# Optimization experiments

Measured on AMD Instinct MI355X. Metric: run time of the kernel, lower is better.

The kernel has to match this reference:

```python
"""Two-layer hybrid decoder trunk: parallel causal multi-scale pooling mixer + multi-head latent attention,
merged by per-channel sigmoid gates (Griffin-style), followed by a dense SwiGLU FFN. 16 learned meta tokens
are prepended before layer 0 and dropped from the output.

Inputs:  x (BATCH, SEQ, D_MODEL) float32 plus learned parameters (per-layer tensors stacked on a leading DEPTH axis).
Output:  (BATCH, SEQ, D_MODEL).
"""
import jax, jax.numpy as jnp
from jax import lax

D_MODEL = 1024
BATCH = 16
SEQ = 2048
DEPTH = 2

N_META = 16
POOL_WINDOWS = (2, 4, 8, 16)
POOL_GROUP = 128
POOL_WIDTH = POOL_GROUP * len(POOL_WINDOWS)
N_HEADS = 16
QK_NOPE = 64
QK_ROPE = 32
V_DIM = 64
Q_RANK = 256
KV_RANK = 128
QK_DIM = QK_NOPE + QK_ROPE
ATT_WIDTH = N_HEADS * V_DIM
SM_SCALE = QK_DIM ** -0.5
ROPE_THETA = 10000.0
Q_BLOCK = 128
D_FF = -(-8 * D_MODEL // (3 * 256)) * 256
NORM_EPS = 1e-6
MASK_VALUE = -1e30
D_IN = POOL_WIDTH + Q_RANK + KV_RANK + QK_ROPE + 2 * D_MODEL
IN_OFFSETS = (POOL_WIDTH,
              POOL_WIDTH + Q_RANK,
              POOL_WIDTH + Q_RANK + KV_RANK,
              POOL_WIDTH + Q_RANK + KV_RANK + QK_ROPE,
              POOL_WIDTH + Q_RANK + KV_RANK + QK_ROPE + D_MODEL)


def rmsnorm(x, g):
    xf = x.astype(jnp.float32)
    y = xf * lax.rsqrt(jnp.mean(xf * xf, axis=-1, keepdims=True) + NORM_EPS)
    return (y * g.astype(jnp.float32)).astype(x.dtype)


def rope_tables(length):
    inv = 1.0 / (ROPE_THETA ** (jnp.arange(0, QK_ROPE, 2, dtype=jnp.float32) / QK_ROPE))
    ang = jnp.arange(length, dtype=jnp.float32)[:, None] * inv[None, :]
    return jnp.cos(ang), jnp.sin(ang)


def apply_rope(x, cos, sin):
    xf = x.astype(jnp.float32)
    x1, x2 = jnp.split(xf, 2, axis=-1)
    out = jnp.concatenate([x1 * cos - x2 * sin, x1 * sin + x2 * cos], axis=-1)
    return out.astype(x.dtype)


def pool_mixer(u, pool_w, pool_scale):
    B, L, _ = u.shape
    cs = jnp.cumsum(u.astype(jnp.float32), axis=1)
    cs0 = jnp.concatenate([jnp.zeros((B, 1, POOL_WIDTH), jnp.float32), cs], axis=1)
    t = jnp.arange(L, dtype=jnp.float32)[:, None]
    groups = []
    for g, w in enumerate(POOL_WINDOWS):
        c = cs0[:, :, g * POOL_GROUP:(g + 1) * POOL_GROUP]
        prev = jnp.pad(c[:, :L + 1 - w], ((0, 0), (w, 0), (0, 0)))
        wsum = (c - prev)[:, 1:]
        count = jnp.minimum(t + 1.0, float(w))
        ug = u[:, :, g * POOL_GROUP:(g + 1) * POOL_GROUP].astype(jnp.float32)
        groups.append(wsum / count - ug)
    y = jnp.stack(groups, axis=2).astype(u.dtype)
    y = jnp.einsum('blgc,gcd->blgd', y, pool_w).reshape(B, L, POOL_WIDTH)
    return y * pool_scale


def mla_attention(q_nope, q_rope, k_nope, k_rope, v):
    L = q_nope.shape[1]
    outs = []
    for start in range(0, L, Q_BLOCK):
        end = min(start + Q_BLOCK, L)
        s = (jnp.einsum('bqhd,bkhd->bhqk', q_nope[:, start:end], k_nope[:, :end])
             + jnp.einsum('bqhr,bkr->bhqk', q_rope[:, start:end], k_rope[:, :end]))
        s = s.astype(jnp.float32) * SM_SCALE
        mask = jnp.arange(end)[None, :] <= jnp.arange(start, end)[:, None]
        s = jnp.where(mask[None, None], s, MASK_VALUE)
        p = jax.nn.softmax(s, axis=-1).astype(v.dtype)
        outs.append(jnp.einsum('bhqk,bkhd->bqhd', p, v[:, :end]))
    return jnp.concatenate(outs, axis=1)


def hybrid_layer(h, cos, sin, g_mix, w_in, pool_w, pool_scale, q_norm_g, kv_norm_g, w_uq, w_ukv,
                 w_pa, w_pb, w_o, g_ffn, w_gate, w_up, w_down):
    B, L, _ = h.shape
    hn = rmsnorm(h, g_mix)
    z = hn @ w_in
    u, c_q, c_kv, k_rope, gate_a, gate_b = jnp.split(z, IN_OFFSETS, axis=-1)
    a = pool_mixer(u, pool_w, pool_scale)
    q = (rmsnorm(c_q, q_norm_g) @ w_uq).reshape(B, L, N_HEADS, QK_DIM)
    q_nope, q_rope = q[..., :QK_NOPE], q[..., QK_NOPE:]
    q_rope = apply_rope(q_rope, cos[:, None, :], sin[:, None, :])
    kv = (rmsnorm(c_kv, kv_norm_g) @ w_ukv).reshape(B, L, N_HEADS, QK_NOPE + V_DIM)
    k_nope, v = kv[..., :QK_NOPE], kv[..., QK_NOPE:]
    k_rope = apply_rope(k_rope, cos, sin)
    b = mla_attention(q_nope, q_rope, k_nope, k_rope, v).reshape(B, L, ATT_WIDTH)
    merged = jax.nn.sigmoid(gate_a) * (a @ w_pa) + jax.nn.sigmoid(gate_b) * (b @ w_pb)
    h = h + merged @ w_o
    hn = rmsnorm(h, g_ffn)
    h = h + (jax.nn.silu(hn @ w_gate) * (hn @ w_up)) @ w_down
    return h


def setup_inputs(seed: int = 0) -> dict:
    key = jax.random.key(seed)
    ks = jax.random.split(key, 20)

    def w(k, shape, fan_in):
        return jax.random.normal(k, shape, jnp.float32) * (fan_in ** -0.5)

    def gain(k, shape):
        return 1.0 + 0.05 * jax.random.normal(k, shape, jnp.float32)

    return {
        "x": jax.random.normal(ks[0], (BATCH, SEQ, D_MODEL), jnp.float32),
        "meta_tokens": jax.random.normal(ks[1], (N_META, D_MODEL), jnp.float32),
        "norm_mix_g": gain(ks[2], (DEPTH, D_MODEL)),
        "w_in": w(ks[3], (DEPTH, D_MODEL, D_IN), D_MODEL),
        "pool_w": w(ks[4], (DEPTH, len(POOL_WINDOWS), POOL_GROUP, POOL_GROUP), POOL_GROUP),
        "pool_scale": gain(ks[5], (DEPTH, POOL_WIDTH)),
        "q_norm_g": gain(ks[6], (DEPTH, Q_RANK)),
        "kv_norm_g": gain(ks[7], (DEPTH, KV_RANK)),
        "w_uq": w(ks[8], (DEPTH, Q_RANK, N_HEADS * QK_DIM), Q_RANK),
        "w_ukv": w(ks[9], (DEPTH, KV_RANK, N_HEADS * (QK_NOPE + V_DIM)), KV_RANK),
        "w_pa": w(ks[10], (DEPTH, POOL_WIDTH, D_MODEL), POOL_WIDTH),
        "w_pb": w(ks[11], (DEPTH, ATT_WIDTH, D_MODEL), ATT_WIDTH),
        "w_o": w(ks[12], (DEPTH, D_MODEL, D_MODEL), D_MODEL),
        "norm_ffn_g": gain(ks[13], (DEPTH, D_MODEL)),
        "w_gate": w(ks[14], (DEPTH, D_MODEL, D_FF), D_MODEL),
        "w_up": w(ks[15], (DEPTH, D_MODEL, D_FF), D_MODEL),
        "w_down": w(ks[16], (DEPTH, D_FF, D_MODEL), D_FF),
        "final_norm_g": gain(ks[17], (D_MODEL,)),
    }


def reference(x, meta_tokens, norm_mix_g, w_in, pool_w, pool_scale, q_norm_g, kv_norm_g, w_uq, w_ukv,
              w_pa, w_pb, w_o, norm_ffn_g, w_gate, w_up, w_down, final_norm_g):
    B = x.shape[0]
    meta = jnp.broadcast_to(meta_tokens.astype(x.dtype)[None], (B, N_META, D_MODEL))
    h = jnp.concatenate([meta, x], axis=1)
    cos, sin = rope_tables(h.shape[1])
    for i in range(DEPTH):
        h = hybrid_layer(h, cos, sin, norm_mix_g[i], w_in[i], pool_w[i], pool_scale[i], q_norm_g[i],
                         kv_norm_g[i], w_uq[i], w_ukv[i], w_pa[i], w_pb[i], w_o[i], norm_ffn_g[i],
                         w_gate[i], w_up[i], w_down[i])
    return rmsnorm(h, final_norm_g)[:, N_META:]
```

## Files before the change

kernel.hip:

```cpp
#include <hip/hip_runtime.h>
#include <hip/hip_cooperative_groups.h>
#include <cstdio>
#include <cstdint>
#include <cmath>
namespace cg = cooperative_groups;
namespace pg8 {
#define PG8_LAS __attribute__((address_space(3)))
typedef unsigned short bf16_t;
typedef short bf16x8 __attribute__((ext_vector_type(8)));
typedef float f32x4 __attribute__((ext_vector_type(4)));
typedef unsigned u32x4 __attribute__((ext_vector_type(4)));
constexpr int BM = 256, BK = 64, HALF = 128, HTB = HALF * BK * 2  , STAGE_BYTES = 8 * HTB, NXCD = 8, WGM = 8;

__host__ __device__ __forceinline__ int lds_byte(int r, int c) { const int st = (r >> 4) * 2 + (c >> 5), rr = r & 15, cc = c & 31, ob = rr * 64 + cc * 2; return st * 1024 + (ob ^ (((ob >> 9) & 1) << 5)); }
__host__ __device__ __forceinline__ void stage_rc(int b, int& R, int& C) { const int st = b / 1024, sb = b % 1024, swz = sb ^ (((sb >> 9) & 1) << 5); R = (st >> 1) * 16 + swz / 64; C = (st & 1) * 32 + (swz % 64) / 2; }
__host__ __device__ __forceinline__ int perm32(int rho) { const int n = rho >> 4, i = rho & 15; return 8 * (i >> 2) + 4 * n + (i & 3); }

struct Unit { int pm, pn; };
struct Gemm { const bf16_t* A; const bf16_t* Bt; int M, N, K; };

struct StaticOrder {
    int nM, nN, nwg, G, c;
    __host__ __device__ void init(int M, int N, int G_, int c_) { nM = M / BM; nN = N / BM; nwg = nM * nN; G = G_; c = c_; }
    __host__ __device__ bool next(int i, Unit& u) const {
// ... 67 lines not shown
            const bool last = (t == nt - 2);
            const char* a1 = cA + (size_t)(t + 1) * kstep;
            const char* a2 = last ? nA : cA + (size_t)(t + 2) * kstep; const char* b2 = last ? nB : cB + (size_t)(t + 2) * kstep;
            const char* a3 = a2 + kstep; const char* b3 = b2 + kstep;
            if (last && has_next) S.a_ready(nxt);
            if constexpr (SP2) {
            PG8_LDB(B0, 0, 0); PG8_LDB(B1, 0, 1); PG8_SCHED; PG8_LDA(At, 0, 0); PG8_STAGE(PG8_SA(1, 1), a1 + hstep, voffA);
            PG8_WAIT_V(8); PG8_WAIT_L(0); PG8_BAR; PG8_MMA(0, 0, At, B0); PG8_MMA(0, 1, At, B1); PG8_BAR; PG8_SCHED;
            PG8_LDA(At, 0, 1); PG8_STAGE(PG8_SB(0, 0), b2, voffB); PG8_STAGE(PG8_SB(0, 1), b2 + hstep, voffB); PG8_STAGE(PG8_SA(0, 0), a2, voffA);
            PG8_WAIT_V(8); PG8_WAIT_L(0); PG8_BAR; PG8_MMA(1, 0, At, B0); PG8_MMA(1, 1, At, B1); PG8_BAR; PG8_SCHED;
            PG8_LDB(B0, 1, 0); PG8_LDB(B1, 1, 1); PG8_SCHED; PG8_LDA(At, 1, 0); PG8_STAGE(PG8_SA(0, 1), a2 + hstep, voffA);
            PG8_WAIT_V(8); PG8_WAIT_L(0); PG8_BAR; PG8_MMA(0, 0, At, B0); PG8_MMA(0, 1, At, B1); PG8_BAR; PG8_SCHED;
            PG8_LDA(At, 1, 1); PG8_STAGE(PG8_SB(1, 0), b3, voffB); PG8_STAGE(PG8_SB(1, 1), b3 + hstep, voffB); PG8_STAGE(PG8_SA(1, 0), a3, voffA);
            PG8_WAIT_V(8); PG8_WAIT_L(0); PG8_BAR; PG8_MMA(1, 0, At, B0); PG8_MMA(1, 1, At, B1); PG8_BAR; PG8_SCHED;
            } else {
            PG8_LDB(B0, 0, 0); PG8_SCHED; PG8_LDA(At, 0, 0); PG8_STAGE(PG8_SA(1, 1), a1 + hstep, voffA);
            PG8_WAIT_L(8); PG8_BAR; PG8_WAIT_L(0); PG8_MMA(0, 0, At, B0); PG8_BAR; PG8_SCHED;
            PG8_LDB(B1, 0, 1); PG8_STAGE(PG8_SB(0, 0), b2, voffB);
            PG8_BAR; PG8_WAIT_L(0); PG8_MMA(0, 1, At, B1); PG8_BAR;
            PG8_LDA(At, 0, 1); PG8_STAGE(PG8_SA(0, 0), a2, voffA);
            PG8_BAR; PG8_WAIT_L(0); PG8_MMA(1, 0, At, B0); PG8_BAR; PG8_SCHED;
            PG8_STAGE(PG8_SB(0, 1), b2 + hstep, voffB);
            PG8_WAIT_V(6); PG8_BAR; PG8_MMA(1, 1, At, B1); PG8_BAR;
            PG8_LDB(B0, 1, 0); PG8_SCHED; PG8_LDA(At, 1, 0); PG8_STAGE(PG8_SA(0, 1), a2 + hstep, voffA);
            PG8_WAIT_L(8); PG8_BAR; PG8_WAIT_L(0); PG8_MMA(0, 0, At, B0); PG8_BAR; PG8_SCHED;
            PG8_LDB(B1, 1, 1); PG8_STAGE(PG8_SB(1, 0), b3, voffB);
            PG8_BAR; PG8_WAIT_L(0); PG8_MMA(0, 1, At, B1); PG8_BAR;
            PG8_LDA(At, 1, 1); PG8_STAGE(PG8_SA(1, 0), a3, voffA);
            PG8_BAR; PG8_WAIT_L(0); PG8_MMA(1, 0, At, B0); PG8_BAR; PG8_SCHED;
            PG8_STAGE(PG8_SB(1, 1), b3 + hstep, voffB);
            PG8_WAIT_V(6); PG8_BAR; PG8_MMA(1, 1, At, B1); PG8_BAR;
            }
        }
        if constexpr (ALIGN_EPI) { if (wr == 0) PG8_BAR; }
        if constexpr (!Epi::AFTER_DRAIN) { E(acc, cur, wr, wc, fr, fq); S.done(cur); }
        if (!has_next) break;
#pragma unroll
        for (int a = 0; a < 2; ++a)
#pragma unroll
            for (int b = 0; b < 2; ++b)
#pragma unroll
                for (int m = 0; m < 4; ++m)
#pragma unroll
                    for (int n = 0; n < 2; ++n) acc[a][b][m][n] = (f32x4){0.f, 0.f, 0.f, 0.f};
        cur = nxt; cA = nA; cB = nB; ++ui;
        if constexpr (ALIGN_EPI) { if (wr == 1) PG8_BAR; }
    }
    PG8_WAIT_V(0);
    if constexpr (!ALIGN_EPI) { if (wr == 0) PG8_BAR; }
    PG8_BAR;
    if constexpr (Epi::AFTER_DRAIN) { E.fused(acc, cur, wr, wc, fr, fq, lds, wid, lane); S.done(cur); }
#undef PG8_SA
#undef PG8_SB
#undef PG8_STAGE
#undef PG8_LDA
#undef PG8_LDB
#undef PG8_MMA
#undef PG8_WAIT_V
#undef PG8_WAIT_L
#undef PG8_BAR
#undef PG8_SCHED
}
}
#define LAS __attribute__((address_space(3)))
typedef unsigned short bf16;
typedef float f32x4 __attribute__((ext_vector_type(4)));
typedef float f32x16 __attribute__((ext_vector_type(16)));
typedef short bf16x8 __attribute__((ext_vector_type(8)));
typedef short s16x4 __attribute__((ext_vector_type(4)));
typedef unsigned u32x2 __attribute__((ext_vector_type(2)));
typedef unsigned u32x4 __attribute__((ext_vector_type(4)));

#ifndef MK_COOP
#define MK_COOP 1
#endif

constexpr int NB = 16, SEQ = 2048, NMETA = 16, L = SEQ + NMETA, D = 1024, M = NB * L;
constexpr int DFF = 2816, NH = 16, NZ = 3072;
constexpr float EPS = 1e-6f;
constexpr float QSCALE = 0.10206207261596577f * 1.4426950408889634f;
constexpr int NPHASE = 18;

constexpr size_t MiB = (size_t)1 << 20;
constexpr size_t WS_COS = 0, WS_SIN = 256 * 1024, WS_SS = 1 * MiB, WS_HM = 4 * MiB, WS_KR = 5 * MiB, WS_W = 8 * MiB, W_LAYER = 32 * MiB;
constexpr size_t W_IN = 0, W_UQ = 6 * MiB, W_UKV = 7 * MiB, W_C = 8 * MiB, W_PB = 9 * MiB, W_O = 11 * MiB, W_GU = 13 * MiB, W_D = 24 * MiB;
constexpr size_t WS_HB = 72 * MiB;
constexpr size_t OUT_Y = 0, OUT_CQ = 33 * MiB, OUT_CKV = 50 * MiB, OUT_AO = 0;
constexpr size_t WS_ZG = 137 * MiB, WS_BIG = 266 * MiB, WS_Q = WS_BIG, WS_KV = WS_BIG + 97 * MiB, WS_Z1 = WS_BIG, WS_MG = WS_BIG, WS_ACT = WS_BIG;
constexpr size_t WS_END = 492 * MiB;
static_assert(WS_SS + (size_t)M * 16 * 4 <= WS_HM && WS_KR + (size_t)M * 32 * 2 <= WS_W && WS_W + 2 * W_LAYER <= WS_HB, "ws map 1");
static_assert(WS_HB + (size_t)M * 1024 * 2 <= WS_ZG && WS_ZG + (size_t)M * 2048 * 2 <= WS_BIG && WS_Q + (size_t)M * 1536 * 2 <= WS_KV && WS_KV + (size_t)M * 2048 * 2 <= WS_END, "ws map 2");
static_assert(WS_ACT + (size_t)M * DFF * 2 <= WS_END && OUT_CKV + (size_t)M * 128 * 2 <= (size_t)128 * MiB && OUT_CQ + (size_t)M * 256 * 2 <= OUT_CKV && OUT_Y + (size_t)M * 512 * 2 <= OUT_CQ && OUT_AO + (size_t)M * 1024 * 2 <= (size_t)128 * MiB, "ws map 3");
static_assert(W_D + (size_t)1024 * DFF * 2 <= W_LAYER, "ws map 4");

struct Params {
    const float* in[18];
    float* out; unsigned char* ws;
    int ph_lo, ph_hi;
};

__device__ __forceinline__ const float* INP(const Params& p, int i) { asm volatile("" : "+s"(i)); return p.in[i]; }
__device__ __forceinline__ unsigned pk2(float lo, float hi) {
    typedef float f2_t __attribute__((ext_vector_type(2))); typedef __bf16 b2_t __attribute__((ext_vector_type(2)));
    f2_t v = {lo, hi}; b2_t b = __builtin_convertvector(v, b2_t); return __builtin_bit_cast(unsigned, b);
}
__device__ __forceinline__ float bflo(unsigned w) { return __uint_as_float(w << 16); }
__device__ __forceinline__ float bfhi(unsigned w) { return __uint_as_float(w & 0xffff0000u); }
__device__ __forceinline__ float bf1(bf16 x) { return __uint_as_float((unsigned)x << 16); }
__device__ __forceinline__ float wave_sum(float v) {
#pragma unroll
    for (int o = 1; o < 64; o <<= 1) v += __shfl_xor(v, o);
    return v;
}
__device__ __forceinline__ float sigmoidf_(float x) { return __builtin_amdgcn_rcpf(1.0f + __builtin_amdgcn_exp2f(-1.4426950408889634f * x)); }
__device__ __forceinline__ float row_rstd(const float* ss, int row) {
    const f32x4* p = (const f32x4*)(ss + (size_t)row * 16); const f32x4 a = p[0], b = p[1], c = p[2], d = p[3];
    const float s = ((a.x + a.y) + (a.z + a.w)) + ((b.x + b.y) + (b.z + b.w)) + ((c.x + c.y) + (c.z + c.w)) + ((d.x + d.y) + (d.z + d.w));
    return rsqrtf(s * (1.0f / 1024.0f) + EPS);
}

namespace pg8 {
#define EPI_ROW(ai, m) (u.pm * 256 + (ai) * 128 + wr * 64 + (m) * 16 + fr)
#define EPI_COL8(bj) (u.pn * 256 + (bj) * 128 + wc * 32 + 8 * fq)
#define EPI_LOOP_ROWS _Pragma("unroll") for (int ai = 0; ai < 2; ++ai) _Pragma("unroll") for (int m = 0; m < 4; ++m)
#define EPI_LOOP_BJ _Pragma("unroll") for (int bj = 0; bj < 2; ++bj)
typedef unsigned u32x2e __attribute__((ext_vector_type(2)));
__device__ __forceinline__ u32x4 pack8(const f32x4 a, const f32x4 b) { u32x4 w; w.x = pk2(a[0], a[1]); w.y = pk2(a[2], a[3]); w.z = pk2(b[0], b[1]); w.w = pk2(b[2], b[3]); return w; }
__device__ __forceinline__ f32x4 unlo(const u32x4 w) { return (f32x4){bflo(w.x), bfhi(w.x), bflo(w.y), bfhi(w.y)}; }
__device__ __forceinline__ f32x4 unhi(const u32x4 w) { return (f32x4){bflo(w.z), bfhi(w.z), bflo(w.w), bfhi(w.w)}; }
__device__ __forceinline__ f32x4 sig4(const f32x4 v) { return (f32x4){sigmoidf_(v[0]), sigmoidf_(v[1]), sigmoidf_(v[2]), sigmoidf_(v[3])}; }

struct EpiZ {
    static constexpr bool PERM = true, AFTER_DRAIN = false;
    const float* ss; bf16_t* z1; bf16_t* zg;
    __device__ __forceinline__ void operator()(const f32x4 (&acc)[2][2][4][2], const Unit& u, int wr, int wc, int fr, int fq) const {
        const bool gate = u.pn >= 4;
        EPI_LOOP_ROWS { const int row = EPI_ROW(ai, m); const float rs = row_rstd(ss, row);
            EPI_LOOP_BJ { const int col = EPI_COL8(bj); f32x4 v0 = acc[ai][bj][m][0] * rs, v1 = acc[ai][bj][m][1] * rs;
                if (gate) { *(u32x4*)(zg + (size_t)row * 2048 + (col - 1024)) = pack8(sig4(v0), sig4(v1)); }
                else { *(u32x4*)(z1 + (size_t)row * 1024 + col) = pack8(v0, v1); } } }
    }
};
struct EpiBf {
    static constexpr bool PERM = true, AFTER_DRAIN = false;
    bf16_t* o; int ldc;
    __device__ __forceinline__ void operator()(const f32x4 (&acc)[2][2][4][2], const Unit& u, int wr, int wc, int fr, int fq) const {
        EPI_LOOP_ROWS { const int row = EPI_ROW(ai, m);
            EPI_LOOP_BJ { *(u32x4*)(o + (size_t)row * ldc + EPI_COL8(bj)) = pack8(acc[ai][bj][m][0], acc[ai][bj][m][1]); } }
    }
};
struct EpiQ {
    static constexpr bool PERM = true, AFTER_DRAIN = false;
    bf16_t* q; const float* cs; const float* sn;
    __device__ __forceinline__ void operator()(const f32x4 (&acc)[2][2][4][2], const Unit& u, int wr, int wc, int fr, int fq) const {
        const bool rope = u.pn >= 4;
        EPI_LOOP_ROWS { const int row = EPI_ROW(ai, m); const int t = row % L;
            f32x4 c4 = {1.f, 1.f, 1.f, 1.f}, s4 = {0.f, 0.f, 0.f, 0.f};
            if (rope) { c4 = *(const f32x4*)(cs + t * 16 + 4 * fq); s4 = *(const f32x4*)(sn + t * 16 + 4 * fq); }
            EPI_LOOP_BJ { const f32x4 x1 = acc[ai][bj][m][0], x2 = acc[ai][bj][m][1]; f32x4 o1, o2;
                if (rope) { o1 = x1 * c4 - x2 * s4; o2 = x1 * s4 + x2 * c4; } else { o1 = x1; o2 = x2; }
                *(u32x4*)(q + (size_t)row * 1536 + EPI_COL8(bj)) = pack8(o1 * QSCALE, o2 * QSCALE); } }
    }
};
struct EpiTA {
    static constexpr bool PERM = true, AFTER_DRAIN = false;
    bf16_t* zg;
// ... 107 lines not shown
          cs[idx] = (float)cv; sn[idx] = (float)sv; }
    }
    { bf16* hb = (bf16*)(ws + WS_HB); float* ss = (float*)(ws + WS_SS);
      for (int m = gw; m < M; m += NGW) { const int b = m / L, t = m - b * L;
          const float* src = t < NMETA ? INP(p, 1) + (size_t)t * D : INP(p, 0) + ((size_t)b * SEQ + (t - NMETA)) * D;
          float s = 0.f;
#pragma unroll
          for (int j = 0; j < 4; ++j) { const f32x4 v = *(const f32x4*)(src + 256 * j + 4 * lane); s += (v[0] * v[0] + v[1] * v[1]) + (v[2] * v[2] + v[3] * v[3]);
              u32x2 w; w.x = pk2(v[0], v[1]); w.y = pk2(v[2], v[3]); *(u32x2*)(hb + (size_t)m * 1024 + 256 * j + 4 * lane) = w; }
          s = wave_sum(s);
          if (lane < 16) ss[(size_t)m * 16 + lane] = lane == 0 ? s : 0.f; }
    }
}

__device__ __forceinline__ void phase_elem(const Params& p, int l) {
    int tid_ = threadIdx.x; asm volatile("" : "+v"(tid_));
    const int lane = tid_ & 63, wave = __builtin_amdgcn_readfirstlane(tid_ >> 6), gw = blockIdx.x * 8 + wave, NGW = gridDim.x * 8; (void)wave;
    unsigned char* ws = p.ws;
    const bf16* Z1 = (const bf16*)(ws + WS_Z1); bf16* Y = (bf16*)((unsigned char*)p.out + OUT_Y); bf16* CQ = (bf16*)((unsigned char*)p.out + OUT_CQ); bf16* CKV = (bf16*)((unsigned char*)p.out + OUT_CKV); bf16* KR = (bf16*)(ws + WS_KR);
    const float* cs = (const float*)(ws + WS_COS); const float* sn = (const float*)(ws + WS_SIN);
    const float* qg = INP(p, 6) + l * 256; const float* kg = INP(p, 7) + l * 128;
    const f32x4 qg4 = *(const f32x4*)(qg + 4 * lane); const float kg0 = kg[2 * lane], kg1 = kg[2 * lane + 1];
    const int grp = lane >> 4, win = 2 << grp;
    for (int m = gw; m < M; m += NGW) { const int b = m / L, t = m - b * L; const bf16* z = Z1 + (size_t)m * 1024;
        { const u32x2 v = *(const u32x2*)(z + 512 + 4 * lane); const float a0 = bflo(v.x), a1 = bfhi(v.x), a2 = bflo(v.y), a3 = bfhi(v.y);
          const float s = wave_sum((a0 * a0 + a1 * a1) + (a2 * a2 + a3 * a3)); const float rs = rsqrtf(s * (1.0f / 256.0f) + EPS);
          u32x2 w; w.x = pk2(a0 * rs * qg4[0], a1 * rs * qg4[1]); w.y = pk2(a2 * rs * qg4[2], a3 * rs * qg4[3]); *(u32x2*)(CQ + (size_t)m * 256 + 4 * lane) = w; }
        { const unsigned v = *(const unsigned*)(z + 768 + 2 * lane); const float a0 = bflo(v), a1 = bfhi(v);
          const float s = wave_sum(a0 * a0 + a1 * a1); const float rs = rsqrtf(s * (1.0f / 128.0f) + EPS);
          *(unsigned*)(CKV + (size_t)m * 128 + 2 * lane) = pk2(a0 * rs * kg0, a1 * rs * kg1); }
        if (lane < 16) { const float x1 = bf1(z[896 + lane]), x2 = bf1(z[912 + lane]); const float c = cs[t * 16 + lane], s = sn[t * 16 + lane];
          const int kp = 8 * (lane >> 2) + (lane & 3); KR[(size_t)m * 32 + kp] = (bf16)(pk2(x1 * c - x2 * s, 0.f) & 0xffffu); KR[(size_t)m * 32 + kp + 4] = (bf16)(pk2(x1 * s + x2 * c, 0.f) & 0xffffu); }
        { const int cnt = (t + 1) < win ? (t + 1) : win; float sum[8], cur[8];
          { const u32x4 v = *(const u32x4*)(z + 8 * lane); cur[0] = bflo(v.x); cur[1] = bfhi(v.x); cur[2] = bflo(v.y); cur[3] = bfhi(v.y); cur[4] = bflo(v.z); cur[5] = bfhi(v.z); cur[6] = bflo(v.w); cur[7] = bfhi(v.w); }
#pragma unroll
          for (int e = 0; e < 8; ++e) sum[e] = cur[e];
#pragma unroll
          for (int j = 1; j < 16; ++j) if (j < cnt) { const u32x4 v = *(const u32x4*)(z - (size_t)j * 1024 + 8 * lane);
              sum[0] += bflo(v.x); sum[1] += bfhi(v.x); sum[2] += bflo(v.y); sum[3] += bfhi(v.y); sum[4] += bflo(v.z); sum[5] += bfhi(v.z); sum[6] += bflo(v.w); sum[7] += bfhi(v.w); }
          const float ic = 1.0f / (float)cnt; u32x4 o;
          o.x = pk2(sum[0] * ic - cur[0], sum[1] * ic - cur[1]); o.y = pk2(sum[2] * ic - cur[2], sum[3] * ic - cur[3]);
          o.z = pk2(sum[4] * ic - cur[4], sum[5] * ic - cur[5]); o.w = pk2(sum[6] * ic - cur[6], sum[7] * ic - cur[7]);
          *(u32x4*)(Y + (size_t)m * 512 + 8 * lane) = o; }
    }
}

__device__ __forceinline__ void phase_final(const Params& p) {
    int tid_ = threadIdx.x; asm volatile("" : "+v"(tid_));
    const int lane = tid_ & 63, wave = __builtin_amdgcn_readfirstlane(tid_ >> 6), gw = blockIdx.x * 8 + wave, NGW = gridDim.x * 8;
    const float* ss = (const float*)(p.ws + WS_SS); const float* g = INP(p, 17); const bf16* hb = (const bf16*)(p.ws + WS_HB);
    const f32x4 g0 = *(const f32x4*)(g + 8 * lane), g1 = *(const f32x4*)(g + 8 * lane + 4), g2 = *(const f32x4*)(g + 512 + 8 * lane), g3 = *(const f32x4*)(g + 512 + 8 * lane + 4);
    for (int r = gw; r < NB * SEQ; r += NGW) { const int b = r / SEQ, t = r - b * SEQ; const int m = b * L + NMETA + t;
        const float rs = row_rstd(ss, m); float* o = p.out + (size_t)r * D; const bf16* h = hb + (size_t)m * 1024;
        const u32x4 a = *(const u32x4*)(h + 8 * lane), c2 = *(const u32x4*)(h + 512 + 8 * lane);
        *(f32x4*)(o + 8 * lane) = pg8::unlo(a) * rs * g0; *(f32x4*)(o + 8 * lane + 4) = pg8::unhi(a) * rs * g1;
        *(f32x4*)(o + 512 + 8 * lane) = pg8::unlo(c2) * rs * g2; *(f32x4*)(o + 512 + 8 * lane + 4) = pg8::unhi(c2) * rs * g3; }
}

namespace att {
constexpr int KROW = 208, KBUF = 64 * KROW, VBUF = 8192, OFF_K = 0, OFF_V = 2 * KBUF, LDS_BYTES = 2 * KBUF + 2 * VBUF;
__device__ __forceinline__ int crow(int r, int hi) { return (r & 3) + 8 * (r >> 2) + 4 * hi; }
#define ATT_MFMA(a, b, c) __builtin_amdgcn_mfma_f32_32x32x16_bf16((a), (b), (c), 0, 0, 0)
typedef short v4i16_t __attribute__((ext_vector_type(4)));
__device__ __forceinline__ s16x4 vtr(const LAS unsigned char* p) { return __builtin_bit_cast(s16x4, __builtin_amdgcn_ds_read_tr16_b64_v4i16((LAS v4i16_t*)p)); }

__device__ __forceinline__ void attn_unit(LAS unsigned char* lds, const bf16* Q, const bf16* KV, const bf16* KR, bf16* AO, int b, int h, int qi) {
    int tid_ = threadIdx.x; asm volatile("" : "+v"(tid_));
    const int tid = tid_, lane = tid & 63, wid = tid >> 6, r32 = lane & 31, hi = lane >> 5;
    const int row0 = NMETA + 256 * (qi - 1), nt = 4 * qi + 1;
    const int qrow = row0 + 32 * wid + r32, qrc = qrow < 0 ? 0 : qrow;
    const size_t rb = (size_t)b * L;
    bf16x8 qf[6];
    { const bf16* qp = Q + (rb + qrc) * 1536;
#pragma unroll
      for (int d0 = 0; d0 < 4; ++d0) qf[d0] = *(const bf16x8*)(qp + h * 64 + 16 * d0 + 8 * hi);
#pragma unroll
      for (int d0 = 4; d0 < 6; ++d0) qf[d0] = *(const bf16x8*)(qp + 1024 + h * 32 + 16 * (d0 - 4) + 8 * hi); }
    const int lk = tid >> 3, lc = tid & 7, rk = (tid >> 2) & 63, rc = tid & 3;
    u32x4 pk_ = {0, 0, 0, 0}, pv_ = {0, 0, 0, 0}, pr_ = {0, 0, 0, 0};
#define ATT_GLOAD(kt) do { int kg = 64 * (kt) + lk; kg = kg > L - 1 ? L - 1 : kg; const bf16* kp = KV + (rb + kg) * 2048 + h * 128 + lc * 8; pk_ = *(const u32x4*)kp; pv_ = *(const u32x4*)(kp + 64); \
        if (tid < 256) { int kg2 = 64 * (kt) + rk; kg2 = kg2 > L - 1 ? L - 1 : kg2; pr_ = *(const u32x4*)(KR + (rb + kg2) * 32 + rc * 8); } } while (0)
#define ATT_LSTORE(bufi) do { *(LAS u32x4*)(lds + OFF_K + (bufi) * KBUF + lk * KROW + lc * 16) = pk_; *(LAS u32x4*)(lds + OFF_V + (bufi) * VBUF + (lc >> 2) * 4096 + lk * 64 + (lc & 3) * 16) = pv_; \
        if (tid < 256) *(LAS u32x4*)(lds + OFF_K + (bufi) * KBUF + rk * KROW + 128 + rc * 16) = pr_; } while (0)
    float mrun = -INFINITY, lrun = 0.f; f32x16 o0, o1;
#pragma unroll
    for (int i = 0; i < 16; ++i) { o0[i] = 0.f; o1[i] = 0.f; }
    ATT_GLOAD(0); ATT_LSTORE(0); __syncthreads();
    for (int kt = 0; kt < nt; ++kt) {
        const int buf = kt & 1;
        if (kt + 1 < nt) ATT_GLOAD(kt + 1);
        f32x16 p0, p1;
#pragma unroll
        for (int i = 0; i < 16; ++i) { p0[i] = 0.f; p1[i] = 0.f; }
        const LAS unsigned char* kb = lds + OFF_K + buf * KBUF + r32 * KROW + hi * 16;
#pragma unroll
        for (int d0 = 0; d0 < 6; ++d0) { const bf16x8 a0 = *(const LAS bf16x8*)(kb + d0 * 32), a1 = *(const LAS bf16x8*)(kb + 32 * KROW + d0 * 32);
            p0 = ATT_MFMA(a0, qf[d0], p0); p1 = ATT_MFMA(a1, qf[d0], p1); }
        if (64 * kt + 63 > row0 + 32 * wid) {
#pragma unroll
            for (int i = 0; i < 16; ++i) { const int key = 64 * kt + crow(i, hi); if (key > qrc) p0[i] = -INFINITY; if (key + 32 > qrc) p1[i] = -INFINITY; }
        }
        float mx = fmaxf(p0[0], p1[0]);
#pragma unroll
        for (int i = 1; i < 16; ++i) mx = fmaxf(mx, fmaxf(p0[i], p1[i]));
        mx = fmaxf(mx, __shfl_xor(mx, 32));
        const float mnew = fmaxf(mrun, mx), alpha = __builtin_amdgcn_exp2f(mrun - mnew);
        float ls = 0.f;
#pragma unroll
        for (int i = 0; i < 16; ++i) { p0[i] = __builtin_amdgcn_exp2f(p0[i] - mnew); p1[i] = __builtin_amdgcn_exp2f(p1[i] - mnew); ls += p0[i] + p1[i]; }
        lrun = lrun * alpha + ls; mrun = mnew;
#pragma unroll
        for (int i = 0; i < 16; ++i) { o0[i] *= alpha; o1[i] *= alpha; }
        bf16x8 pa[4];
#pragma unroll
        for (int s = 0; s < 2; ++s) { u32x4 w;
            w.x = pk2(p0[8 * s + 0], p0[8 * s + 1]); w.y = pk2(p0[8 * s + 2], p0[8 * s + 3]); w.z = pk2(p0[8 * s + 4], p0[8 * s + 5]); w.w = pk2(p0[8 * s + 6], p0[8 * s + 7]); pa[s] = __builtin_bit_cast(bf16x8, w);
            w.x = pk2(p1[8 * s + 0], p1[8 * s + 1]); w.y = pk2(p1[8 * s + 2], p1[8 * s + 3]); w.z = pk2(p1[8 * s + 4], p1[8 * s + 5]); w.w = pk2(p1[8 * s + 6], p1[8 * s + 7]); pa[2 + s] = __builtin_bit_cast(bf16x8, w); }
        const LAS unsigned char* vb = lds + OFF_V + buf * VBUF + (4 * hi + ((lane & 15) >> 2)) * 64 + ((lane >> 4) & 1) * 32 + (lane & 3) * 8;
#pragma unroll
        for (int ks = 0; ks < 4; ++ks) {
            const s16x4 l0 = vtr(vb + ks * 1024), h0 = vtr(vb + ks * 1024 + 512), l1 = vtr(vb + 4096 + ks * 1024), h1 = vtr(vb + 4096 + ks * 1024 + 512);
            const bf16x8 v0 = {l0[0], l0[1], l0[2], l0[3], h0[0], h0[1], h0[2], h0[3]}, v1 = {l1[0], l1[1], l1[2], l1[3], h1[0], h1[1], h1[2], h1[3]};
            o0 = ATT_MFMA(v0, pa[ks], o0); o1 = ATT_MFMA(v1, pa[ks], o1); }
        if (kt + 1 < nt) ATT_LSTORE(buf ^ 1);
        __syncthreads();
    }
    const float lt = lrun + __shfl_xor(lrun, 32), inv = 1.0f / lt;
    if (qrow >= 0) { bf16* op = AO + (rb + qrow) * 1024 + h * 64;
#pragma unroll
        for (int g = 0; g < 4; ++g) { u32x2 w0, w1;
            w0.x = pk2(o0[4 * g] * inv, o0[4 * g + 1] * inv); w0.y = pk2(o0[4 * g + 2] * inv, o0[4 * g + 3] * inv);
            w1.x = pk2(o1[4 * g] * inv, o1[4 * g + 1] * inv); w1.y = pk2(o1[4 * g + 2] * inv, o1[4 * g + 3] * inv);
            *(u32x2*)(op + 8 * g + 4 * hi) = w0; *(u32x2*)(op + 32 + 8 * g + 4 * hi) = w1; } }
#undef ATT_GLOAD
#undef ATT_LSTORE
}
}

#ifndef DUP_MASK
#define DUP_MASK 0
#endif
constexpr int LDS_BYTES = 131072 + 1024;
__global__ void __launch_bounds__(512, 2) mk_fwd(Params p) {
    extern __shared__ __attribute__((aligned(16))) unsigned char lds_raw[];
    LAS unsigned char* lds = (LAS unsigned char*)lds_raw;
    const int G = gridDim.x;
    unsigned char* ws = p.ws;
    const int lo = p.ph_lo, hi = p.ph_hi;
#define IN(k) (lo <= (k) && (k) < hi)
#define SEAM(k) do { if (IN(k) && IN((k) + 1)) { cg::this_grid().sync(); } } while (0)
    bf16* HB = (bf16*)(ws + WS_HB); float* SS = (float*)(ws + WS_SS); bf16* ZG = (bf16*)(ws + WS_ZG);

    if (IN(0)) for (int rep_ = 0; rep_ < 1 + ((DUP_MASK >> 8) & 1); ++rep_) { if (rep_) cg::this_grid().sync(); prologue(p, lds); }
    SEAM(0);
    for (int l = 0; l < 2; ++l) {
        const int pb = 1 + 8 * l;
        unsigned char* wl = ws + WS_W + (size_t)l * W_LAYER;
        if (IN(pb + 0)) for (int rep_ = 0; rep_ < 1 + ((DUP_MASK >> 0) & 1); ++rep_) { if (rep_) cg::this_grid().sync();
            pg8::Gemm g{HB, (const bf16*)(wl + W_IN), M, NZ, 1024}; pg8::StaticOrder S; S.init(M, NZ, G, (int)blockIdx.x);
            pg8::EpiZ E{SS, (bf16*)(ws + WS_Z1), ZG};
            pg8::gemm_phase<pg8::EpiZ, pg8::StaticOrder, true, true>(lds, g, S, E);
        }
        SEAM(pb + 0);
        if (IN(pb + 1)) for (int rep_ = 0; rep_ < 1 + ((DUP_MASK >> 1) & 1); ++rep_) { if (rep_) cg::this_grid().sync(); phase_elem(p, l); }
        SEAM(pb + 1);
        if (IN(pb + 2)) for (int rep_ = 0; rep_ < 1 + ((DUP_MASK >> 2) & 1); ++rep_) { if (rep_) cg::this_grid().sync();
            { pg8::Gemm g{(const bf16*)((unsigned char*)p.out + OUT_CQ), (const bf16*)(wl + W_UQ), M, 1536, 256}; pg8::StaticOrder S; S.init(M, 1536, G, (int)blockIdx.x);
              pg8::EpiQ E{(bf16*)(ws + WS_Q), (const float*)(ws + WS_COS), (const float*)(ws + WS_SIN)};
              pg8::gemm_phase<pg8::EpiQ, pg8::StaticOrder, true, true>(lds, g, S, E); }
            { pg8::Gemm g{(const bf16*)((unsigned char*)p.out + OUT_CKV), (const bf16*)(wl + W_UKV), M, 2048, 128}; pg8::StaticOrder S; S.init(M, 2048, G, (int)blockIdx.x);
              pg8::EpiBf E{(bf16*)(ws + WS_KV), 2048};
              pg8::gemm_phase<pg8::EpiBf, pg8::StaticOrder, true, true>(lds, g, S, E); }
            { pg8::Gemm g{(const bf16*)((unsigned char*)p.out + OUT_Y), (const bf16*)(wl + W_C), M, 1024, 512}; pg8::StaticOrder S; S.init(M, 1024, G, (int)blockIdx.x);
              pg8::EpiTA E{ZG};
              pg8::gemm_phase<pg8::EpiTA, pg8::StaticOrder, true, true>(lds, g, S, E); }
        }
        SEAM(pb + 2);
        if (IN(pb + 3)) for (int rep_ = 0; rep_ < 1 + ((DUP_MASK >> 3) & 1); ++rep_) { if (rep_) cg::this_grid().sync();
            for (int bh = blockIdx.x; bh < NB * NH; bh += G)
                for (int qi = 8; qi >= 0; --qi)
                    att::attn_unit(lds, (const bf16*)(ws + WS_Q), (const bf16*)(ws + WS_KV), (const bf16*)(ws + WS_KR), (bf16*)((unsigned char*)p.out + OUT_AO), bh / NH, bh % NH, qi);
        }
        SEAM(pb + 3);
        if (IN(pb + 4)) for (int rep_ = 0; rep_ < 1 + ((DUP_MASK >> 4) & 1); ++rep_) { if (rep_) cg::this_grid().sync();
            pg8::Gemm g{(const bf16*)((unsigned char*)p.out + OUT_AO), (const bf16*)(wl + W_PB), M, 1024, 1024}; pg8::StaticOrder S; S.init(M, 1024, G, (int)blockIdx.x);
            pg8::EpiMG E{ZG, (bf16*)(ws + WS_MG)};
            pg8::gemm_phase<pg8::EpiMG, pg8::StaticOrder, true, true>(lds, g, S, E);
        }
        SEAM(pb + 4);
        if (IN(pb + 5)) for (int rep_ = 0; rep_ < 1 + (((DUP_MASK >> 5) & 1) && l == 0 ? 1 : 0); ++rep_) { if (rep_) cg::this_grid().sync();
            pg8::Gemm g{(const bf16*)(ws + WS_MG), (const bf16*)(wl + W_O), M, 1024, 1024}; pg8::StaticOrder S; S.init(M, 1024, G, (int)blockIdx.x);
            pg8::EpiRes E{INP(p, 0), INP(p, 1), l == 0, HB, SS};
            pg8::gemm_phase<pg8::EpiRes, pg8::StaticOrder, true, true>(lds, g, S, E);
        }
        SEAM(pb + 5);
        if (IN(pb + 6)) for (int rep_ = 0; rep_ < 1 + ((DUP_MASK >> 6) & 1); ++rep_) { if (rep_) cg::this_grid().sync();
            pg8::Gemm g{HB, (const bf16*)(wl + W_GU), M, 2 * DFF, 1024}; pg8::StaticOrder S; S.init(M, 2 * DFF, G, (int)blockIdx.x);
            pg8::EpiSw E{SS, (bf16*)(ws + WS_ACT)};
            pg8::gemm_phase<pg8::EpiSw, pg8::StaticOrder, true, true>(lds, g, S, E);
        }
        SEAM(pb + 6);
        if (IN(pb + 7)) for (int rep_ = 0; rep_ < 1 + ((DUP_MASK >> 7) & 1); ++rep_) { if (rep_) cg::this_grid().sync();
            pg8::Gemm g{(const bf16*)(ws + WS_ACT), (const bf16*)(wl + W_D), M, 1024, DFF}; pg8::StaticOrder S; S.init(M, 1024, G, (int)blockIdx.x);
            pg8::EpiRes E{INP(p, 0), INP(p, 1), false, HB, SS};
            pg8::gemm_phase<pg8::EpiRes, pg8::StaticOrder, true, true>(lds, g, S, E);
        }
        SEAM(pb + 7);
    }
    if (IN(17)) { phase_final(p); }
#undef IN
#undef SEAM
}

extern "C" void kernel_launch(void* const* d_in, const int* in_sizes, int n_in, void* d_out, int out_size, void* d_ws, size_t ws_size, hipStream_t stream) {
    static int grid = 0;
    if (grid == 0) {
        if (n_in != 18 || out_size != NB * SEQ * D || ws_size < WS_END) { fprintf(stderr, "kernel_launch: unexpected shapes (n_in %d out %d ws %zu need %zu)\n", n_in, out_size, ws_size, (size_t)WS_END); grid = -1; return; }
        int dev = 0, cus = 0, per_cu = 0;
        hipGetDevice(&dev); hipDeviceGetAttribute(&cus, hipDeviceAttributeMultiprocessorCount, dev);
        if (hipFuncSetAttribute((const void*)mk_fwd, hipFuncAttributeMaxDynamicSharedMemorySize, LDS_BYTES) != hipSuccess) { fprintf(stderr, "kernel_launch: hipFuncSetAttribute failed\n"); grid = -1; return; }
        if (hipOccupancyMaxActiveBlocksPerMultiprocessor(&per_cu, (const void*)mk_fwd, 512, LDS_BYTES) != hipSuccess || per_cu < 1) { fprintf(stderr, "kernel_launch: occupancy query says %d\n", per_cu); per_cu = 1; }
        (void)hipGetLastError();
        grid = cus;
    }
    if (grid < 0) return;
    Params p{};
    for (int i = 0; i < 18; ++i) p.in[i] = (const float*)d_in[i];
    p.out = (float*)d_out; p.ws = (unsigned char*)d_ws;
#if MK_COOP
    p.ph_lo = 0; p.ph_hi = NPHASE;
    void* args[] = {&p};
    hipError_t e = hipLaunchCooperativeKernel((const void*)mk_fwd, dim3(grid), dim3(512), args, LDS_BYTES, stream);
    if (e != hipSuccess) fprintf(stderr, "kernel_launch: cooperative launch failed: %s (grid %d)\n", hipGetErrorString(e), grid);
#else
    for (int k = 0; k < NPHASE; ++k) { p.ph_lo = k; p.ph_hi = k + 1; hipLaunchKernelGGL(mk_fwd, dim3(grid), dim3(512), LDS_BYTES, stream, p); }
#endif
}
```

Before: 3.900 ms.

## Replace grid syncs with hierarchical per-XCD barrier and lazy softmax rescale

Adds a two-level grid barrier: blocks first count arrivals per XCD, then one representative per XCD joins a top-level counter. This replaces cooperative-group grid.sync at every phase seam except the first, with the aim of cutting cross-die atomic traffic at each seam. The attention inner loop also switches to a lazy online softmax. It folds the negated running max into the MFMA accumulator init, rescales only when the block max rises by more than a threshold, and uses permlane32_swap for the cross-half max. The risks are spin-timeout fallbacks in the barrier, an extra memset per launch, and possible fp32 range issues because exponents up to 2^8 are allowed before rescaling.

```diff
diff --git a/kernel.hip b/kernel.hip
--- a/kernel.hip
+++ b/kernel.hip
@@ -173,6 +173,7 @@
 constexpr int NPHASE = 18;
 
 constexpr size_t MiB = (size_t)1 << 20;
+constexpr size_t WS_BAR = 512 * 1024;
 constexpr size_t WS_COS = 0, WS_SIN = 256 * 1024, WS_SS = 1 * MiB, WS_HM = 4 * MiB, WS_KR = 5 * MiB, WS_W = 8 * MiB, W_LAYER = 32 * MiB;
 constexpr size_t W_IN = 0, W_UQ = 6 * MiB, W_UKV = 7 * MiB, W_C = 8 * MiB, W_PB = 9 * MiB, W_O = 11 * MiB, W_GU = 13 * MiB, W_D = 24 * MiB;
 constexpr size_t WS_HB = 72 * MiB;
@@ -446,35 +447,39 @@
         if (tid < 256) { int kg2 = 64 * (kt) + rk; kg2 = kg2 > L - 1 ? L - 1 : kg2; pr_ = *(const u32x4*)(KR + (rb + kg2) * 32 + rc * 8); } } while (0)
 #define ATT_LSTORE(bufi) do { *(LAS u32x4*)(lds + OFF_K + (bufi) * KBUF + lk * KROW + lc * 16) = pk_; *(LAS u32x4*)(lds + OFF_V + (bufi) * VBUF + (lc >> 2) * 4096 + lk * 64 + (lc & 3) * 16) = pv_; \
         if (tid < 256) *(LAS u32x4*)(lds + OFF_K + (bufi) * KBUF + rk * KROW + 128 + rc * 16) = pr_; } while (0)
-    float mrun = -INFINITY, lrun = 0.f; f32x16 o0, o1;
-#pragma unroll
-    for (int i = 0; i < 16; ++i) { o0[i] = 0.f; o1[i] = 0.f; }
+    float mrun = 0.f, lrun = 0.f; f32x16 o0, o1, negm;
+#pragma unroll
+    for (int i = 0; i < 16; ++i) { o0[i] = 0.f; o1[i] = 0.f; negm[i] = 0.f; }
     ATT_GLOAD(0); ATT_LSTORE(0); __syncthreads();
     for (int kt = 0; kt < nt; ++kt) {
         const int buf = kt & 1;
         if (kt + 1 < nt) ATT_GLOAD(kt + 1);
         f32x16 p0, p1;
-#pragma unroll
-        for (int i = 0; i < 16; ++i) { p0[i] = 0.f; p1[i] = 0.f; }
         const LAS unsigned char* kb = lds + OFF_K + buf * KBUF + r32 * KROW + hi * 16;
-#pragma unroll
-        for (int d0 = 0; d0 < 6; ++d0) { const bf16x8 a0 = *(const LAS bf16x8*)(kb + d0 * 32), a1 = *(const LAS bf16x8*)(kb + 32 * KROW + d0 * 32);
+        { const bf16x8 a0 = *(const LAS bf16x8*)(kb), a1 = *(const LAS bf16x8*)(kb + 32 * KROW); p0 = ATT_MFMA(a0, qf[0], negm); p1 = ATT_MFMA(a1, qf[0], negm); }
+#pragma unroll
+        for (int d0 = 1; d0 < 6; ++d0) { const bf16x8 a0 = *(const LAS bf16x8*)(kb + d0 * 32), a1 = *(const LAS bf16x8*)(kb + 32 * KROW + d0 * 32);
             p0 = ATT_MFMA(a0, qf[d0], p0); p1 = ATT_MFMA(a1, qf[d0], p1); }
         if (64 * kt + 63 > row0 + 32 * wid) {
 #pragma unroll
             for (int i = 0; i < 16; ++i) { const int key = 64 * kt + crow(i, hi); if (key > qrc) p0[i] = -INFINITY; if (key + 32 > qrc) p1[i] = -INFINITY; }
         }
-        float mx = fmaxf(p0[0], p1[0]);
-#pragma unroll
-        for (int i = 1; i < 16; ++i) mx = fmaxf(mx, fmaxf(p0[i], p1[i]));
-        mx = fmaxf(mx, __shfl_xor(mx, 32));
-        const float mnew = fmaxf(mrun, mx), alpha = __builtin_amdgcn_exp2f(mrun - mnew);
-        float ls = 0.f;
-#pragma unroll
-        for (int i = 0; i < 16; ++i) { p0[i] = __builtin_amdgcn_exp2f(p0[i] - mnew); p1[i] = __builtin_amdgcn_exp2f(p1[i] - mnew); ls += p0[i] + p1[i]; }
-        lrun = lrun * alpha + ls; mrun = mnew;
-#pragma unroll
-        for (int i = 0; i < 16; ++i) { o0[i] *= alpha; o1[i] *= alpha; }
+        float mx = fmaxf(fmaxf(p0[0], p1[0]), fmaxf(p0[1], p1[1]));
+#pragma unroll
+        for (int i = 2; i < 16; i += 2) mx = fmaxf(mx, fmaxf(fmaxf(p0[i], p1[i]), fmaxf(p0[i + 1], p1[i + 1])));
+        { auto rr = __builtin_amdgcn_permlane32_swap(__float_as_uint(mx), __float_as_uint(mx), false, false); mx = fmaxf(__uint_as_float(rr[0]), __uint_as_float(rr[1])); }
+        if (kt == 0 || __any(mx > 8.0f)) {
+            const float dl = kt == 0 ? mx : fmaxf(mx, 0.f); mrun += dl;
+#pragma unroll
+            for (int i = 0; i < 16; ++i) { p0[i] -= dl; p1[i] -= dl; negm[i] = -mrun; }
+            const float alpha = kt == 0 ? 1.0f : __builtin_amdgcn_exp2f(-dl); lrun *= alpha;
+#pragma unroll
+            for (int i = 0; i < 16; ++i) { o0[i] *= alpha; o1[i] *= alpha; }
+        }
+        float ls0 = 0.f, ls1 = 0.f;
+#pragma unroll
+        for (int i = 0; i < 16; ++i) { p0[i] = __builtin_amdgcn_exp2f(p0[i]); p1[i] = __builtin_amdgcn_exp2f(p1[i]); ls0 += p0[i]; ls1 += p1[i]; }
+        lrun += ls0 + ls1;
         bf16x8 pa[4];
 #pragma unroll
         for (int s = 0; s < 2; ++s) { u32x4 w;
@@ -499,6 +504,74 @@
 #undef ATT_GLOAD
 #undef ATT_LSTORE
 }
+}
+
+#define XB_TMO      128
+#define XB_XCNT(j)  (256  + 64 * (j))
+#define XB_XSUB(j)  (1280 + 64 * (j))
+#define XB_XGEN(j)  (2304 + 64 * (j))
+#define XB_TOP      3328
+#define XB_TOPGEN   3392
+#define XCD_BAR_WORDS 3456
+#define XB_SPIN_CAP (1u << 18)
+
+__device__ __forceinline__ unsigned xb_ld(unsigned* p)              { return __hip_atomic_load(p, __ATOMIC_RELAXED, __HIP_MEMORY_SCOPE_AGENT); }
+__device__ __forceinline__ unsigned xb_add(unsigned* p, unsigned v) { return __hip_atomic_fetch_add(p, v, __ATOMIC_RELAXED, __HIP_MEMORY_SCOPE_AGENT); }
+__device__ __forceinline__ unsigned xb_xcc_id() { return (unsigned)__builtin_amdgcn_s_getreg((3 << 11) | 20) & 0xFu; }
+#define XB_SPIN(cond, bar) do { unsigned _sp = 0; while (cond) { __builtin_amdgcn_s_sleep(1); \
+    if ((++_sp & 255u) == 0u) { if (xb_ld(&(bar)[XB_TMO])) break; if (_sp > XB_SPIN_CAP) { atomicAdd(&(bar)[XB_TMO], 1u); break; } } } } while (0)
+
+struct XcdBarrier {
+    unsigned* bar; unsigned x;
+    volatile LAS unsigned* st;
+};
+
+__device__ __forceinline__ XcdBarrier xcd_barrier_post(unsigned* bar, volatile LAS unsigned* st) {
+    XcdBarrier b; b.bar = bar; b.x = xb_xcc_id(); b.st = st;
+    if (threadIdx.x == 0) (void)xb_add(&bar[XB_XCNT(b.x)], 1u);
+    return b;
+}
+__device__ __forceinline__ void xcd_barrier_complete(unsigned* bar, unsigned x, unsigned& nloc, unsigned& nx) {
+    const unsigned G = gridDim.x * gridDim.y * gridDim.z;
+    unsigned sum, cnt, mine, sp = 0u;
+    for (;;) {
+        sum = 0u; cnt = 0u; mine = 0u;
+#pragma unroll
+        for (unsigned j = 0; j < 16; ++j) { const unsigned c = xb_ld(&bar[XB_XCNT(j)]); sum += c; cnt += (c > 0u) ? 1u : 0u; mine = (j == x) ? c : mine; }
+        if (sum == G) break;
+        __builtin_amdgcn_s_sleep(1);
+        if ((++sp & 255u) == 0u) { if (xb_ld(&bar[XB_TMO])) break; if (sp > XB_SPIN_CAP) { atomicAdd(&bar[XB_TMO], 1u); break; } }
+    }
+    nloc = mine > 0u ? mine : 1u; nx = cnt > 0u ? cnt : 1u;
+}
+
+__device__ __forceinline__ void xcd_barrier(const XcdBarrier& b) {
+    asm volatile("s_waitcnt vmcnt(0)" ::: "memory");
+    __syncthreads();
+    if (threadIdx.x == 0) {
+        unsigned* bar = b.bar;
+        __builtin_amdgcn_s_waitcnt(0);
+        unsigned nloc = b.st[0], nx = b.st[1];
+        if (nloc == 0u) { xcd_barrier_complete(bar, b.x, nloc, nx); b.st[0] = nloc; b.st[1] = nx; }
+        const unsigned old = xb_add(&bar[XB_XSUB(b.x)], 1u);
+        const unsigned gen = old / nloc;
+        if (old + 1u == (gen + 1u) * nloc) {
+            __builtin_amdgcn_fence(__ATOMIC_RELEASE, "agent");
+            asm volatile("s_waitcnt vmcnt(0)" ::: "memory");
+            const unsigned og = xb_add(&bar[XB_TOP], 1u);
+            const unsigned tg = og / nx;
+            if (og + 1u == (tg + 1u) * nx) xb_add(&bar[XB_TOPGEN], 1u);
+            else XB_SPIN(xb_ld(&bar[XB_TOPGEN]) == tg, bar);
+            __builtin_amdgcn_fence(__ATOMIC_ACQUIRE, "agent");
+            xb_add(&bar[XB_XGEN(b.x)], 1u);
+            asm volatile("s_waitcnt vmcnt(0)" ::: "memory");
+        } else {
+            XB_SPIN(xb_ld(&bar[XB_XGEN(b.x)]) == gen, bar);
+            __builtin_amdgcn_fence(__ATOMIC_ACQUIRE, "agent");
+            asm volatile("s_waitcnt vmcnt(0)" ::: "memory");
+        }
+    }
+    __syncthreads();
 }
 
 #ifndef DUP_MASK
@@ -509,26 +582,30 @@
     extern __shared__ __attribute__((aligned(16))) unsigned char lds_raw[];
     LAS unsigned char* lds = (LAS unsigned char*)lds_raw;
     const int G = gridDim.x;
+    volatile LAS unsigned* bst = (volatile LAS unsigned*)(lds + 131072 + 512);
+    if (threadIdx.x < 2) bst[threadIdx.x] = 0u;
+    __syncthreads();
+    XcdBarrier bar = xcd_barrier_post((unsigned*)(p.ws + WS_BAR), bst);
     unsigned char* ws = p.ws;
     const int lo = p.ph_lo, hi = p.ph_hi;
 #define IN(k) (lo <= (k) && (k) < hi)
-#define SEAM(k) do { if (IN(k) && IN((k) + 1)) { cg::this_grid().sync(); } } while (0)
+#define SEAM(k) do { if (IN(k) && IN((k) + 1)) { if ((k) == 0) cg::this_grid().sync(); else xcd_barrier(bar); } } while (0)
     bf16* HB = (bf16*)(ws + WS_HB); float* SS = (float*)(ws + WS_SS); bf16* ZG = (bf16*)(ws + WS_ZG);
 
-    if (IN(0)) for (int rep_ = 0; rep_ < 1 + ((DUP_MASK >> 8) & 1); ++rep_) { if (rep_) cg::this_grid().sync(); prologue(p, lds); }
+    if (IN(0)) for (int rep_ = 0; rep_ < 1 + ((DUP_MASK >> 8) & 1); ++rep_) { if (rep_) xcd_barrier(bar); prologue(p, lds); }
     SEAM(0);
     for (int l = 0; l < 2; ++l) {
         const int pb = 1 + 8 * l;
         unsigned char* wl = ws + WS_W + (size_t)l * W_LAYER;
-        if (IN(pb + 0)) for (int rep_ = 0; rep_ < 1 + ((DUP_MASK >> 0) & 1); ++rep_) { if (rep_) cg::this_grid().sync();
+        if (IN(pb + 0)) for (int rep_ = 0; rep_ < 1 + ((DUP_MASK >> 0) & 1); ++rep_) { if (rep_) xcd_barrier(bar);
             pg8::Gemm g{HB, (const bf16*)(wl + W_IN), M, NZ, 1024}; pg8::StaticOrder S; S.init(M, NZ, G, (int)blockIdx.x);
             pg8::EpiZ E{SS, (bf16*)(ws + WS_Z1), ZG};
             pg8::gemm_phase<pg8::EpiZ, pg8::StaticOrder, true, true>(lds, g, S, E);
         }
         SEAM(pb + 0);
-        if (IN(pb + 1)) for (int rep_ = 0; rep_ < 1 + ((DUP_MASK >> 1) & 1); ++rep_) { if (rep_) cg::this_grid().sync(); phase_elem(p, l); }
+        if (IN(pb + 1)) for (int rep_ = 0; rep_ < 1 + ((DUP_MASK >> 1) & 1); ++rep_) { if (rep_) xcd_barrier(bar); phase_elem(p, l); }
         SEAM(pb + 1);
-        if (IN(pb + 2)) for (int rep_ = 0; rep_ < 1 + ((DUP_MASK >> 2) & 1); ++rep_) { if (rep_) cg::this_grid().sync();
+        if (IN(pb + 2)) for (int rep_ = 0; rep_ < 1 + ((DUP_MASK >> 2) & 1); ++rep_) { if (rep_) xcd_barrier(bar);
             { pg8::Gemm g{(const bf16*)((unsigned char*)p.out + OUT_CQ), (const bf16*)(wl + W_UQ), M, 1536, 256}; pg8::StaticOrder S; S.init(M, 1536, G, (int)blockIdx.x);
               pg8::EpiQ E{(bf16*)(ws + WS_Q), (const float*)(ws + WS_COS), (const float*)(ws + WS_SIN)};
               pg8::gemm_phase<pg8::EpiQ, pg8::StaticOrder, true, true>(lds, g, S, E); }
@@ -540,31 +617,31 @@
               pg8::gemm_phase<pg8::EpiTA, pg8::StaticOrder, true, true>(lds, g, S, E); }
         }
         SEAM(pb + 2);
-        if (IN(pb + 3)) for (int rep_ = 0; rep_ < 1 + ((DUP_MASK >> 3) & 1); ++rep_) { if (rep_) cg::this_grid().sync();
+        if (IN(pb + 3)) for (int rep_ = 0; rep_ < 1 + ((DUP_MASK >> 3) & 1); ++rep_) { if (rep_) xcd_barrier(bar);
             for (int bh = blockIdx.x; bh < NB * NH; bh += G)
                 for (int qi = 8; qi >= 0; --qi)
                     att::attn_unit(lds, (const bf16*)(ws + WS_Q), (const bf16*)(ws + WS_KV), (const bf16*)(ws + WS_KR), (bf16*)((unsigned char*)p.out + OUT_AO), bh / NH, bh % NH, qi);
         }
         SEAM(pb + 3);
-        if (IN(pb + 4)) for (int rep_ = 0; rep_ < 1 + ((DUP_MASK >> 4) & 1); ++rep_) { if (rep_) cg::this_grid().sync();
+        if (IN(pb + 4)) for (int rep_ = 0; rep_ < 1 + ((DUP_MASK >> 4) & 1); ++rep_) { if (rep_) xcd_barrier(bar);
             pg8::Gemm g{(const bf16*)((unsigned char*)p.out + OUT_AO), (const bf16*)(wl + W_PB), M, 1024, 1024}; pg8::StaticOrder S; S.init(M, 1024, G, (int)blockIdx.x);
             pg8::EpiMG E{ZG, (bf16*)(ws + WS_MG)};
             pg8::gemm_phase<pg8::EpiMG, pg8::StaticOrder, true, true>(lds, g, S, E);
         }
         SEAM(pb + 4);
-        if (IN(pb + 5)) for (int rep_ = 0; rep_ < 1 + (((DUP_MASK >> 5) & 1) && l == 0 ? 1 : 0); ++rep_) { if (rep_) cg::this_grid().sync();
+        if (IN(pb + 5)) for (int rep_ = 0; rep_ < 1 + (((DUP_MASK >> 5) & 1) && l == 0 ? 1 : 0); ++rep_) { if (rep_) xcd_barrier(bar);
             pg8::Gemm g{(const bf16*)(ws + WS_MG), (const bf16*)(wl + W_O), M, 1024, 1024}; pg8::StaticOrder S; S.init(M, 1024, G, (int)blockIdx.x);
             pg8::EpiRes E{INP(p, 0), INP(p, 1), l == 0, HB, SS};
             pg8::gemm_phase<pg8::EpiRes, pg8::StaticOrder, true, true>(lds, g, S, E);
         }
         SEAM(pb + 5);
-        if (IN(pb + 6)) for (int rep_ = 0; rep_ < 1 + ((DUP_MASK >> 6) & 1); ++rep_) { if (rep_) cg::this_grid().sync();
+        if (IN(pb + 6)) for (int rep_ = 0; rep_ < 1 + ((DUP_MASK >> 6) & 1); ++rep_) { if (rep_) xcd_barrier(bar);
             pg8::Gemm g{HB, (const bf16*)(wl + W_GU), M, 2 * DFF, 1024}; pg8::StaticOrder S; S.init(M, 2 * DFF, G, (int)blockIdx.x);
             pg8::EpiSw E{SS, (bf16*)(ws + WS_ACT)};
             pg8::gemm_phase<pg8::EpiSw, pg8::StaticOrder, true, true>(lds, g, S, E);
         }
         SEAM(pb + 6);
-        if (IN(pb + 7)) for (int rep_ = 0; rep_ < 1 + ((DUP_MASK >> 7) & 1); ++rep_) { if (rep_) cg::this_grid().sync();
+        if (IN(pb + 7)) for (int rep_ = 0; rep_ < 1 + ((DUP_MASK >> 7) & 1); ++rep_) { if (rep_) xcd_barrier(bar);
             pg8::Gemm g{(const bf16*)(ws + WS_ACT), (const bf16*)(wl + W_D), M, 1024, DFF}; pg8::StaticOrder S; S.init(M, 1024, G, (int)blockIdx.x);
             pg8::EpiRes E{INP(p, 0), INP(p, 1), false, HB, SS};
             pg8::gemm_phase<pg8::EpiRes, pg8::StaticOrder, true, true>(lds, g, S, E);
@@ -591,6 +668,7 @@
     Params p{};
     for (int i = 0; i < 18; ++i) p.in[i] = (const float*)d_in[i];
     p.out = (float*)d_out; p.ws = (unsigned char*)d_ws;
+    if (hipMemsetAsync((char*)d_ws + WS_BAR, 0, XCD_BAR_WORDS * 4, stream) != hipSuccess) { fprintf(stderr, "kernel_launch: memset of the barrier words failed\n"); return; }
 #if MK_COOP
     p.ph_lo = 0; p.ph_hi = NPHASE;
     void* args[] = {&p};
```

Measured after the change: 3.580 ms. 1.09x faster.
